# Kernel optimization log

Hardware: AMD Instinct MI355X
Metric: run time of the kernel (lower is better)

The kernel has to match this reference:

```python
"""Hybrid bidirectional encoder trunk: DEPTH layers, each a macaron sandwich-normalised block

    x = x + 1/2 * PostNorm(SwiGLU_1(PreNorm(x)))
    x = x + PostNorm(W_out [ Fourier-heads(u_A) ; MultiScalePool-groups(u_B) ]),  u = PreNorm(x) W_in
    x = x + 1/2 * PostNorm(SwiGLU_2(PreNorm(x)))

The token-mixing sub-layer uses parallel head groups (Hymba style): ONE combined input
projection W_in whose output columns are split between 4 Fourier heads (FNet-style real part of
the 2-D DFT over (positions, head channels), then a per-head linear map) and 4 pooling groups
(PoolFormer-style centred mean pooling with windows 2/4/8/16 in cumulative-sum form, minus the
token, then a per-group linear map and a learned per-channel scale). Head-group outputs are
concatenated and passed through ONE output projection W_out.

Inputs : x (BATCH, SEQ, D_MODEL) float32, per-layer parameters stacked on a leading DEPTH axis.
Output : (BATCH, SEQ, D_MODEL) float32.
"""
import jax, jax.numpy as jnp
from jax import lax

D_MODEL = 1024
BATCH = 16
SEQ = 2048
DEPTH = 4

D_MIX = D_MODEL
D_FOURIER = D_MIX // 2
D_POOL = D_MIX - D_FOURIER
N_FOURIER_HEADS = 4
FOURIER_HEAD_DIM = D_FOURIER // N_FOURIER_HEADS
POOL_WINDOWS = (2, 4, 8, 16)
N_POOL_GROUPS = len(POOL_WINDOWS)
POOL_GROUP_DIM = D_POOL // N_POOL_GROUPS
D_FF = 128 * ((8 * D_MODEL // 3 + 127) // 128)
EPS = 1e-6


def rms_norm(x, g):
    xf = x.astype(jnp.float32)
    y = xf * lax.rsqrt(jnp.mean(xf * xf, axis=-1, keepdims=True) + EPS)
    return (y * g.astype(jnp.float32)).astype(x.dtype)


def swiglu(h, w_gate, w_up, w_down):
    a = jnp.einsum('bsd,df->bsf', h, w_gate)
    b = jnp.einsum('bsd,df->bsf', h, w_up)
    return jnp.einsum('bsf,fd->bsd', jax.nn.silu(a) * b, w_down)


def fourier_heads(u, w):
    B, S, _ = u.shape
    uh = u.reshape(B, S, N_FOURIER_HEADS, FOURIER_HEAD_DIM).astype(jnp.float32)
    f = jnp.fft.fft2(uh, axes=(1, 3), norm='ortho').real.astype(u.dtype)
    return jnp.einsum('bshc,hcd->bshd', f, w).reshape(B, S, D_FOURIER)


def centred_window_mean(u, radius):
    S = u.shape[1]
    cs = jnp.pad(jnp.cumsum(u, axis=1), ((0, 0), (1, 0), (0, 0)))
    cs = jnp.pad(cs, ((0, 0), (radius, radius), (0, 0)), mode='edge')
    win = cs[:, 2 * radius + 1:2 * radius + 1 + S] - cs[:, :S]
    t = jnp.arange(S)
    count = (jnp.minimum(t + radius, S - 1) - jnp.maximum(t - radius, 0) + 1).astype(jnp.float32)
    return win / count[None, :, None]


def pool_groups(u, w, scale):
    B, S, _ = u.shape
    uf = u.reshape(B, S, N_POOL_GROUPS, POOL_GROUP_DIM).astype(jnp.float32)
    diffs = jnp.stack(
        [centred_window_mean(uf[:, :, g], win // 2) - uf[:, :, g] for g, win in enumerate(POOL_WINDOWS)],
        axis=2).astype(u.dtype)
    y = jnp.einsum('bsgc,gcd->bsgd', diffs, w).reshape(B, S, D_POOL)
    return y * scale


def setup_inputs(seed: int = 0) -> dict:
    key = jax.random.key(seed)
    ks = jax.random.split(key, 24)

    def normal(k, shape, fan_in):
        return jax.random.normal(k, shape, jnp.float32) * (fan_in ** -0.5)

    def gain(k, shape):
        return 1.0 + 0.02 * jax.random.normal(k, shape, jnp.float32)

    L, D, F = DEPTH, D_MODEL, D_FF
    return {
        "x": jax.random.normal(ks[0], (BATCH, SEQ, D), jnp.float32),
        "ffn1_pre_g": gain(ks[1], (L, D)),
        "ffn1_w_gate": normal(ks[2], (L, D, F), D),
        "ffn1_w_up": normal(ks[3], (L, D, F), D),
        "ffn1_w_down": normal(ks[4], (L, F, D), F),
        "ffn1_post_g": gain(ks[5], (L, D)),
        "mix_pre_g": gain(ks[6], (L, D)),
        "w_in": normal(ks[7], (L, D, D_MIX), D),
        "fourier_w": normal(ks[8], (L, N_FOURIER_HEADS, FOURIER_HEAD_DIM, FOURIER_HEAD_DIM), FOURIER_HEAD_DIM),
        "pool_w": normal(ks[9], (L, N_POOL_GROUPS, POOL_GROUP_DIM, POOL_GROUP_DIM), POOL_GROUP_DIM),
        "pool_scale": gain(ks[10], (L, D_POOL)),
        "w_out": normal(ks[11], (L, D_MIX, D), D_MIX),
        "mix_post_g": gain(ks[12], (L, D)),
        "ffn2_pre_g": gain(ks[13], (L, D)),
        "ffn2_w_gate": normal(ks[14], (L, D, F), D),
        "ffn2_w_up": normal(ks[15], (L, D, F), D),
        "ffn2_w_down": normal(ks[16], (L, F, D), F),
        "ffn2_post_g": gain(ks[17], (L, D)),
    }


def reference(x, ffn1_pre_g, ffn1_w_gate, ffn1_w_up, ffn1_w_down, ffn1_post_g,
              mix_pre_g, w_in, fourier_w, pool_w, pool_scale, w_out, mix_post_g,
              ffn2_pre_g, ffn2_w_gate, ffn2_w_up, ffn2_w_down, ffn2_post_g):
    for l in range(DEPTH):
        h = rms_norm(x, ffn1_pre_g[l])
        x = x + 0.5 * rms_norm(swiglu(h, ffn1_w_gate[l], ffn1_w_up[l], ffn1_w_down[l]), ffn1_post_g[l])

        h = rms_norm(x, mix_pre_g[l])
        u = jnp.einsum('bsd,dm->bsm', h, w_in[l])
        y_fourier = fourier_heads(u[..., :D_FOURIER], fourier_w[l])
        y_pool = pool_groups(u[..., D_FOURIER:], pool_w[l], pool_scale[l])
        y = jnp.einsum('bsm,md->bsd', jnp.concatenate([y_fourier, y_pool], axis=-1), w_out[l])
        x = x + rms_norm(y, mix_post_g[l])

        h = rms_norm(x, ffn2_pre_g[l])
        x = x + 0.5 * rms_norm(swiglu(h, ffn2_w_gate[l], ffn2_w_up[l], ffn2_w_down[l]), ffn2_post_g[l])
    return x
```

## Files before the change

kernel.hip:

```cpp
#include <hip/hip_runtime.h>
#include <hip/hip_cooperative_groups.h>
#include <cstdio>
#include <cstdint>
namespace cg = cooperative_groups;

#ifndef GEMM_REPS
#define GEMM_REPS 1
#endif
#ifndef NORM_REPS
#define NORM_REPS 1
#endif
#ifndef POOL_REPS
#define POOL_REPS 1
#endif
#ifndef FOLD_REPS
#define FOLD_REPS 1
#endif
#ifndef PREP_REPS
#define PREP_REPS 1
#endif
#ifndef MULTI_LAUNCH
#define MULTI_LAUNCH 0
#endif

#define LAS __attribute__((address_space(3)))
typedef unsigned short bf16_t;
typedef short bf16x8 __attribute__((ext_vector_type(8)));
typedef float f32x4 __attribute__((ext_vector_type(4)));
typedef unsigned u32x4 __attribute__((ext_vector_type(4)));
typedef unsigned u32x2 __attribute__((ext_vector_type(2)));

__device__ __forceinline__ int tid_opaque() { int t; asm volatile("v_mov_b32 %0, %1" : "=v"(t) : "v"(threadIdx.x)); return t; }

constexpr int NTOK = 32768, DM = 1024, FF = 2816, NL = 4, SEQ = 2048, NB = 16;
constexpr float EPS = 1e-6f;
constexpr int NTHREADS = 512;
constexpr int LDS_STAGE = 131072;
constexpr int LDS_BYTES = LDS_STAGE + 16;

constexpr size_t SZ_WGU = (size_t)NL * 2 * 5632 * 1024 * 2;
constexpr size_t SZ_WD = (size_t)NL * 2 * 1024 * 2816 * 2;
constexpr size_t SZ_WA = (size_t)NL * 1024 * 1024 * 2;
constexpr size_t SZ_WB = (size_t)NL * 512 * 1024 * 2;
constexpr size_t SZ_WO = (size_t)NL * 1024 * 1024 * 2;
constexpr size_t SZ_TM = (size_t)2048 * 4096 * 2;
constexpr size_t SZ_MCS = (size_t)NL * 4 * 128 * 256 * 4;
constexpr size_t SZ_H = (size_t)NTOK * 1024 * 2;
constexpr size_t SZ_Y = (size_t)NTOK * 1024 * 2;
constexpr size_t SZ_HID = (size_t)NTOK * 2816 * 2;
constexpr size_t OFF_WGU = 0;
constexpr size_t OFF_WD = OFF_WGU + SZ_WGU;
constexpr size_t OFF_WA = OFF_WD + SZ_WD;
constexpr size_t OFF_WB = OFF_WA + SZ_WA;
constexpr size_t OFF_WO = OFF_WB + SZ_WB;
constexpr size_t OFF_TM = OFF_WO + SZ_WO;
constexpr size_t OFF_MCS = OFF_TM + SZ_TM;
constexpr size_t OFF_H = OFF_MCS + SZ_MCS;
constexpr size_t OFF_Y = OFF_H + SZ_H;
constexpr size_t OFF_HID = OFF_Y + SZ_Y;
constexpr size_t OFF_PT = OFF_HID;
constexpr size_t SZ_PT = (size_t)NB * 512 * 4096 * 2;
constexpr size_t OFF_Q = OFF_PT + SZ_PT;
constexpr size_t SZ_Q = (size_t)NTOK * 512 * 2;
constexpr size_t OFF_YCAT = OFF_Q + SZ_Q;
constexpr size_t SZ_YCAT = (size_t)NTOK * 1024 * 2;
constexpr size_t OFF_BAR = OFF_HID + SZ_HID;
constexpr size_t SZ_BAR = 16384;
constexpr size_t WS_END = OFF_BAR + SZ_BAR;
static_assert(OFF_YCAT + SZ_YCAT <= OFF_BAR, "alias region");

struct Params { const float* in[18]; float* out; unsigned char* ws; int ph_lo, ph_hi; };

namespace pg8 {
constexpr int BM = 256, BK = 64, HALF = 128, HTB = HALF * BK * 2, STAGE_BYTES = 8 * HTB, NXCD = 8, WGM = 8;
__host__ __device__ __forceinline__ int lds_byte(int r, int c) { const int st = (r >> 4) * 2 + (c >> 5), rr = r & 15, cc = c & 31, ob = rr * 64 + cc * 2; return st * 1024 + (ob ^ (((ob >> 9) & 1) << 5)); }
__host__ __device__ __forceinline__ void stage_rc(int b, int& R, int& C) { const int st = b / 1024, sb = b % 1024, swz = sb ^ (((sb >> 9) & 1) << 5); R = (st >> 1) * 16 + swz / 64; C = (st & 1) * 32 + (swz % 64) / 2; }
__host__ __device__ __forceinline__ int perm32(int rho) { const int n = rho >> 4, i = rho & 15; return 8 * (i >> 2) + 4 * n + (i & 3); }

struct Unit { int pm, pn; };
struct Gemm { const bf16_t* A; const bf16_t* Bt; int M, N, K; };

struct Order {
    int nM, nN, nwg, G, c, mode;
    __device__ void init(int M, int N, int G_, int c_, int mode_) { nM = M / BM; nN = N / BM; nwg = nM * nN; G = G_; c = c_; mode = mode_; }
    __device__ bool next(int i, Unit& u) const {
        const long L = (long)i * G + c; if (L >= nwg) return false;
        if (mode == 1) { const int xcd = (int)L & 7, j = (int)L >> 3; const int b = 2 * xcd + (j >> 4); u.pn = b * 2 + ((j >> 3) & 1); u.pm = j & 7; return true; }
        int wgid = (int)L; { const int q = nwg / NXCD, r = nwg % NXCD, xcd = wgid % NXCD, off = wgid / NXCD; wgid = (xcd < r ? xcd * (q + 1) : r * (q + 1) + (xcd - r) * q) + off; }
        const int nig = WGM * nN, gid = wgid / nig, fm = gid * WGM, gsz = (nM - fm) < WGM ? (nM - fm) : WGM;
        u.pm = fm + ((wgid % nig) % gsz); u.pn = (wgid % nig) / gsz; return true;
    }
    __device__ __forceinline__ void a_ready(const Unit&) const {}
    __device__ __forceinline__ void done(const Unit&) const {}
};

__device__ __forceinline__ unsigned cvt_pk_bf16(float lo, float hi) { unsigned r; asm volatile("v_cvt_pk_bf16_f32 %0, %1, %2" : "=v"(r) : "v"(lo), "v"(hi)); return r; }

struct EpiMap {
    static constexpr bool PERM = true, AFTER_DRAIN = false;
    bf16_t* O; int ldc; int mode; int dry;
    __device__ __forceinline__ void operator()(const f32x4 (&acc)[2][2][4][2], const Unit& u, int wr, int wc, int fr, int fq) const {
        if (dry) return;
        size_t tb; int ld = ldc;
        if (mode == 0) tb = (size_t)u.pm * 256 * (size_t)ldc + (size_t)u.pn * 256;
        else if (mode == 1) { tb = ((size_t)((u.pn >> 3) * 512 + (u.pm & 1) * 256)) * 4096 + (size_t)((u.pm >> 1) * 2048 + (u.pn & 7) * 256); ld = 4096; }
        else { tb = ((size_t)((u.pn >> 1) * 2048 + u.pm * 256)) * 1024 + (size_t)((u.pn & 1) * 256); ld = 1024; }
        bf16_t* base = O + tb + (size_t)(wr * 64 + fr) * ld + wc * 32 + 8 * fq;
#pragma unroll
        for (int ai = 0; ai < 2; ++ai)
#pragma unroll
            for (int m = 0; m < 4; ++m) { bf16_t* rowp = base + (size_t)(ai * HALF + m * 16) * ld;
#pragma unroll
                for (int bj = 0; bj < 2; ++bj) { const f32x4 v0 = acc[ai][bj][m][0], v1 = acc[ai][bj][m][1];
                    u32x4 w; w.x = cvt_pk_bf16(v0[0], v0[1]); w.y = cvt_pk_bf16(v0[2], v0[3]); w.z = cvt_pk_bf16(v1[0], v1[1]); w.w = cvt_pk_bf16(v1[2], v1[3]);
                    *(u32x4*)(rowp + bj * HALF) = w; } }
    }
};
__device__ __forceinline__ float silu_mul(float a, float b) { return a * __builtin_amdgcn_rcpf(1.0f + __expf(-a)) * b; }
struct EpiSwiGLU {
    static constexpr bool PERM = true, AFTER_DRAIN = false;
    bf16_t* O; int dry;
    __device__ __forceinline__ void operator()(const f32x4 (&acc)[2][2][4][2], const Unit& u, int wr, int wc, int fr, int fq) const {
        if (dry) return;
        bf16_t* base = O + (size_t)(u.pm * 256 + wr * 64 + fr) * FF + u.pn * 128 + wc * 32 + 8 * fq;
#pragma unroll
        for (int ai = 0; ai < 2; ++ai)
#pragma unroll
            for (int m = 0; m < 4; ++m) { bf16_t* rowp = base + (size_t)(ai * HALF + m * 16) * FF;
                const f32x4 g0 = acc[ai][0][m][0], g1 = acc[ai][0][m][1], u0 = acc[ai][1][m][0], u1 = acc[ai][1][m][1];
                u32x4 w; w.x = cvt_pk_bf16(silu_mul(g0[0], u0[0]), silu_mul(g0[1], u0[1])); w.y = cvt_pk_bf16(silu_mul(g0[2], u0[2]), silu_mul(g0[3], u0[3]));
                w.z = cvt_pk_bf16(silu_mul(g1[0], u1[0]), silu_mul(g1[1], u1[1])); w.w = cvt_pk_bf16(silu_mul(g1[2], u1[2]), silu_mul(g1[3], u1[3]));
                *(u32x4*)rowp = w; }
    }
};

template <class Epi, class Sched, bool ALIGN_EPI = false, bool SP2 = false>
__device__ __forceinline__ void gemm_phase(LAS unsigned char* lds, const Gemm g, const Sched& S, const Epi& E) {
    const int tid = tid_opaque(), wid = __builtin_amdgcn_readfirstlane(tid >> 6), lane = tid & 63, wr = wid >> 2, wc = wid & 3, fr = lane & 15, fq = lane >> 4;
    const int K = g.K, nt = K / BK;
    unsigned voffA[2], voffB[2];
#pragma unroll
    for (int i = 0; i < 2; ++i) { int R, C; stage_rc(tid * 16 + i * 8192, R, C); const int Rb = Epi::PERM ? ((R & ~31) + perm32(R & 31)) : R;
        voffA[i] = (unsigned)(R * K + C) * 2u; voffB[i] = (unsigned)(Rb * K + C) * 2u; }
    const size_t kstep = (size_t)(BK * 2);
    const size_t hstep = (size_t)HALF * K * 2;
    const size_t tstep = 2 * hstep;
// ... 82 lines not shown
        for (int a = 0; a < 2; ++a)
#pragma unroll
            for (int b = 0; b < 2; ++b)
#pragma unroll
                for (int m = 0; m < 4; ++m)
#pragma unroll
                    for (int n = 0; n < 2; ++n) acc[a][b][m][n] = (f32x4){0.f, 0.f, 0.f, 0.f};
        cur = nxt; cA = nA; cB = nB; ++ui;
        if constexpr (ALIGN_EPI) { if (wr == 1) PG8_BAR; }
    }
    PG8_WAIT_V(0);
    if constexpr (!ALIGN_EPI) { if (wr == 0) PG8_BAR; }
    PG8_BAR;
#undef PG8_SA
#undef PG8_SB
#undef PG8_STAGE
#undef PG8_LDA
#undef PG8_LDB
#undef PG8_MMA
#undef PG8_WAIT_V
#undef PG8_WAIT_L
#undef PG8_BAR
#undef PG8_SCHED
}
}

__device__ __forceinline__ float wave_sum(float v) {
    v += __shfl_xor(v, 32); v += __shfl_xor(v, 16); v += __shfl_xor(v, 8); v += __shfl_xor(v, 4); v += __shfl_xor(v, 2); v += __shfl_xor(v, 1); return v;
}
__device__ __forceinline__ float bf_lo(unsigned u) { return __uint_as_float(u << 16); }
__device__ __forceinline__ float bf_hi(unsigned u) { return __uint_as_float(u & 0xffff0000u); }

struct NormRows { f32x4 x0[4], x1[4]; u32x2 y0[4], y1[4]; };
__device__ __forceinline__ void norm_load(NormRows& r, const bf16_t* y, const float* xin, int row, int nw, int lane, bool has_y) {
    const int r1 = row + nw; const size_t o0 = (size_t)row * DM + lane * 4, o1 = (size_t)(r1 < NTOK ? r1 : row) * DM + lane * 4;
#pragma unroll
    for (int j = 0; j < 4; ++j) { r.x0[j] = __builtin_nontemporal_load((const f32x4*)(xin + o0 + 256 * j)); r.x1[j] = __builtin_nontemporal_load((const f32x4*)(xin + o1 + 256 * j)); }
    if (has_y) {
#pragma unroll
        for (int j = 0; j < 4; ++j) { r.y0[j] = __builtin_nontemporal_load((const u32x2*)(y + o0 + 256 * j)); r.y1[j] = __builtin_nontemporal_load((const u32x2*)(y + o1 + 256 * j)); }
    }
}
__device__ __forceinline__ void norm_phase(const bf16_t* y, const float* xin, float* xout, bf16_t* h, const float* gpost, const float* gpre, float coef, int G) {
    const int tid = tid_opaque(); const int lane = tid & 63, wid = tid >> 6;
    const int gw = blockIdx.x * 8 + wid, nw = G * 8;
    const bool has_y = (y != nullptr), has_h = (h != nullptr);
    f32x4 gp[4], gq[4];
#pragma unroll
    for (int j = 0; j < 4; ++j) {
        gp[j] = has_y ? *(const f32x4*)(gpost + lane * 4 + 256 * j) : (f32x4){0.f, 0.f, 0.f, 0.f};
        gq[j] = has_h ? *(const f32x4*)(gpre + lane * 4 + 256 * j) : (f32x4){0.f, 0.f, 0.f, 0.f};
    }
    NormRows cur, nxt;
    if (gw < NTOK) norm_load(cur, y, xin, gw, nw, lane, has_y);
    for (int row = gw; row < NTOK; row += 2 * nw) {
        if (row + 2 * nw < NTOK) norm_load(nxt, y, xin, row + 2 * nw, nw, lane, has_y);
        const int r1 = row + nw; const bool ok1 = r1 < NTOK;
        const size_t o0 = (size_t)row * DM + lane * 4, o1 = (size_t)(ok1 ? r1 : row) * DM + lane * 4;
        f32x4 x0[4], x1[4];
#pragma unroll
        for (int j = 0; j < 4; ++j) { x0[j] = cur.x0[j]; x1[j] = cur.x1[j]; }
        if (has_y) {
            f32x4 v0[4], v1[4]; float s0 = 0.f, s1 = 0.f;
#pragma unroll
            for (int j = 0; j < 4; ++j) {
                v0[j] = (f32x4){bf_lo(cur.y0[j].x), bf_hi(cur.y0[j].x), bf_lo(cur.y0[j].y), bf_hi(cur.y0[j].y)};
                v1[j] = (f32x4){bf_lo(cur.y1[j].x), bf_hi(cur.y1[j].x), bf_lo(cur.y1[j].y), bf_hi(cur.y1[j].y)};
                s0 += (v0[j][0] * v0[j][0] + v0[j][1] * v0[j][1]) + (v0[j][2] * v0[j][2] + v0[j][3] * v0[j][3]);
                s1 += (v1[j][0] * v1[j][0] + v1[j][1] * v1[j][1]) + (v1[j][2] * v1[j][2] + v1[j][3] * v1[j][3]);
            }
            s0 = wave_sum(s0); s1 = wave_sum(s1);
            const float c0 = coef * rsqrtf(s0 * (1.0f / DM) + EPS), c1 = coef * rsqrtf(s1 * (1.0f / DM) + EPS);
#pragma unroll
            for (int j = 0; j < 4; ++j) { x0[j] += v0[j] * gp[j] * c0; x1[j] += v1[j] * gp[j] * c1; }
        }
#pragma unroll
        for (int j = 0; j < 4; ++j) { *(f32x4*)(xout + o0 + 256 * j) = x0[j]; if (ok1) *(f32x4*)(xout + o1 + 256 * j) = x1[j]; }
        if (has_h) {
            float s0 = 0.f, s1 = 0.f;
#pragma unroll
            for (int j = 0; j < 4; ++j) {
                s0 += (x0[j][0] * x0[j][0] + x0[j][1] * x0[j][1]) + (x0[j][2] * x0[j][2] + x0[j][3] * x0[j][3]);
                s1 += (x1[j][0] * x1[j][0] + x1[j][1] * x1[j][1]) + (x1[j][2] * x1[j][2] + x1[j][3] * x1[j][3]);
            }
            s0 = wave_sum(s0); s1 = wave_sum(s1);
            const float c0 = rsqrtf(s0 * (1.0f / DM) + EPS), c1 = rsqrtf(s1 * (1.0f / DM) + EPS);
#pragma unroll
            for (int j = 0; j < 4; ++j) {
                const f32x4 a = x0[j] * gq[j] * c0, b = x1[j] * gq[j] * c1;
                u32x2 wa, wb; wa.x = pg8::cvt_pk_bf16(a[0], a[1]); wa.y = pg8::cvt_pk_bf16(a[2], a[3]); wb.x = pg8::cvt_pk_bf16(b[0], b[1]); wb.y = pg8::cvt_pk_bf16(b[2], b[3]);
                *(u32x2*)(h + o0 + 256 * j) = wa; if (ok1) *(u32x2*)(h + o1 + 256 * j) = wb;
            }
        }
        cur = nxt;
    }
}

__device__ __forceinline__ void transpose_phase(const Params& p, LAS unsigned char* lds, int G) {
    LAS float* T = (LAS float*)lds;
    const int tid = tid_opaque();
    constexpr int TPL = 4480;
    const int nrounds = NL * TPL / 4;
    bf16_t* WGU = (bf16_t*)(p.ws + OFF_WGU); bf16_t* WD = (bf16_t*)(p.ws + OFF_WD); bf16_t* WO = (bf16_t*)(p.ws + OFF_WO);
    for (int R = blockIdx.x; R < nrounds; R += G) {
        const int ti0 = R * 4, l = ti0 / TPL, r = ti0 % TPL; int m = r / 704; if (m > 6) m = 6; const int t0 = r - m * 704;
        const float* src; int N, tn; bf16_t* dst; int ldd, kind;
        if (m == 0) { src = p.in[2] + (size_t)l * 1024 * 2816; N = 2816; tn = 44; dst = WGU + (size_t)(l * 2 + 0) * 5632 * 1024; ldd = 1024; kind = 0; }
        else if (m == 1) { src = p.in[3] + (size_t)l * 1024 * 2816; N = 2816; tn = 44; dst = WGU + (size_t)(l * 2 + 0) * 5632 * 1024; ldd = 1024; kind = 1; }
        else if (m == 2) { src = p.in[4] + (size_t)l * 2816 * 1024; N = 1024; tn = 16; dst = WD + (size_t)(l * 2 + 0) * 1024 * 2816; ldd = 2816; kind = 2; }
        else if (m == 3) { src = p.in[14] + (size_t)l * 1024 * 2816; N = 2816; tn = 44; dst = WGU + (size_t)(l * 2 + 1) * 5632 * 1024; ldd = 1024; kind = 0; }
        else if (m == 4) { src = p.in[15] + (size_t)l * 1024 * 2816; N = 2816; tn = 44; dst = WGU + (size_t)(l * 2 + 1) * 5632 * 1024; ldd = 1024; kind = 1; }
        else if (m == 5) { src = p.in[16] + (size_t)l * 2816 * 1024; N = 1024; tn = 16; dst = WD + (size_t)(l * 2 + 1) * 1024 * 2816; ldd = 2816; kind = 2; }
        else { src = p.in[11] + (size_t)l * 1024 * 1024; N = 1024; tn = 16; dst = WO + (size_t)l * 1024 * 1024; ldd = 1024; kind = 2; }
        f32x4 v[4][2];
#pragma unroll
        for (int q = 0; q < 4; ++q) { const int t = t0 + q, kt = t / tn, ntile = t - kt * tn;
#pragma unroll
            for (int i = 0; i < 2; ++i) v[q][i] = *(const f32x4*)(src + (size_t)(kt * 64 + (tid >> 4) + 32 * i) * N + ntile * 64 + (tid & 15) * 4); }
#pragma unroll
        for (int q = 0; q < 4; ++q)
#pragma unroll
            for (int i = 0; i < 2; ++i) { LAS float* d = T + q * 4160 + ((tid >> 4) + 32 * i) * 65 + (tid & 15) * 4; d[0] = v[q][i][0]; d[1] = v[q][i][1]; d[2] = v[q][i][2]; d[3] = v[q][i][3]; }
        __syncthreads();
#pragma unroll
        for (int q = 0; q < 4; ++q) { const int t = t0 + q, kt = t / tn, ntile = t - kt * tn;
            const int nl = tid >> 3, k8 = (tid & 7) * 8; const int n = ntile * 64 + nl;
            const int drow = (kind == 2) ? n : ((n >> 7) * 256 + (n & 127) + (kind == 1 ? 128 : 0));
            const LAS float* s = T + q * 4160 + k8 * 65 + nl;
            u32x4 w; w.x = pg8::cvt_pk_bf16(s[0], s[65]); w.y = pg8::cvt_pk_bf16(s[130], s[195]); w.z = pg8::cvt_pk_bf16(s[260], s[325]); w.w = pg8::cvt_pk_bf16(s[390], s[455]);
            *(u32x4*)(dst + (size_t)drow * ldd + kt * 64 + k8) = w; }
        __syncthreads();
    }
}

__device__ __forceinline__ void tm_phase(const Params& p, int G) {
    bf16_t* TM = (bf16_t*)(p.ws + OFF_TM);
    const int total = 2048 * 4096 / 8; const int tid = tid_opaque();
    for (int e = blockIdx.x * NTHREADS + tid; e < total; e += G * NTHREADS) {
        const int s = e >> 9, k0 = (e & 511) * 8; float v[8];
#pragma unroll
        for (int j = 0; j < 8; ++j) { const int k = k0 + j, kk = k & 2047; const int ph = (s * kk) & 2047; const float a = (float)ph * (1.0f / 1024.0f);
            v[j] = (k < 2048) ? cospif(a) * (1.0f / 512.0f) : -sinpif(a) * (1.0f / 512.0f); }
        u32x4 w; w.x = pg8::cvt_pk_bf16(v[0], v[1]); w.y = pg8::cvt_pk_bf16(v[2], v[3]); w.z = pg8::cvt_pk_bf16(v[4], v[5]); w.w = pg8::cvt_pk_bf16(v[6], v[7]);
        *(u32x4*)(TM + (size_t)e * 8) = w;
    }
}

__device__ __forceinline__ void mcs_phase(const Params& p, LAS unsigned char* lds, int G) {
    LAS float* tab = (LAS float*)lds;
    const int tid = tid_opaque();
    if (tid < 128) { const float a = (float)tid * (1.0f / 64.0f); tab[tid] = cospif(a); tab[128 + tid] = sinpif(a); }
    __syncthreads();
    float* MCS = (float*)(p.ws + OFF_MCS); const float* fw = p.in[8];
    const int total = NL * 4 * 128 * 256;
    for (int e = blockIdx.x * NTHREADS + tid; e < total; e += G * NTHREADS) {
        const int col = e & 255, c = (e >> 8) & 127, lh = e >> 15; const int part = col >> 7, d = col & 127;
        const float* w = fw + (size_t)lh * 128 * 128 + d; float acc = 0.f;
        for (int k = 0; k < 128; ++k) acc += tab[part * 128 + ((c * k) & 127)] * w[(size_t)k * 128];
        MCS[e] = acc;
    }
    __syncthreads();
}

__device__ __forceinline__ void fold_phase(const Params& p, LAS unsigned char* lds, int G) {
    LAS float* Wt = (LAS float*)lds;
    LAS float* Mt = (LAS float*)(lds + 64 * 132 * 4);
    const int tid = tid_opaque();
    const float* MCS = (const float*)(p.ws + OFF_MCS);
    bf16_t* WA = (bf16_t*)(p.ws + OFF_WA); bf16_t* WB = (bf16_t*)(p.ws + OFF_WB);
    const int nitems = NL * 24 * 16;
    for (int it = blockIdx.x; it < nitems; it += G) {
        const int kb = it & 15, ch = (it >> 4) % 24, l = (it >> 4) / 24;
        const float* win = p.in[7] + (size_t)l * 1024 * 1024;
        const float* msrc; int ldm, wcol; bf16_t* dst; const float* scl = nullptr;
        if (ch < 16) { const int h = ch >> 2, cc = ch & 3; msrc = MCS + (size_t)(l * 4 + h) * 128 * 256 + cc * 64; ldm = 256; wcol = h * 128;
            dst = WA + ((size_t)l * 1024 + (cc >> 1) * 512 + h * 128 + (cc & 1) * 64) * 1024; }
        else { const int g = (ch - 16) >> 1, d0 = ((ch - 16) & 1) * 64; msrc = p.in[9] + (size_t)(l * 4 + g) * 128 * 128 + d0; ldm = 128; wcol = 512 + g * 128;
            dst = WB + ((size_t)l * 512 + g * 128 + d0) * 1024; scl = p.in[10] + (size_t)l * 512 + g * 128 + d0; }
#pragma unroll
        for (int i = 0; i < 4; ++i) { const int kk = (tid >> 5) + 16 * i, c4 = (tid & 31) * 4;
            *(LAS f32x4*)(Wt + kk * 132 + c4) = *(const f32x4*)(win + (size_t)(kb * 64 + kk) * 1024 + wcol + c4); }
#pragma unroll
        for (int i = 0; i < 4; ++i) { const int c = (tid >> 4) + 32 * i, j4 = (tid & 15) * 4;
            f32x4 mv = *(const f32x4*)(msrc + (size_t)c * ldm + j4);
            if (scl) mv *= *(const f32x4*)(scl + j4);
            *(LAS f32x4*)(Mt + c * 64 + j4) = mv; }
        __syncthreads();
        const int j = tid & 63, k8 = (tid >> 6) * 8;
        float acc[8];
#pragma unroll
        for (int q = 0; q < 8; ++q) acc[q] = 0.f;
        for (int c4 = 0; c4 < 32; ++c4) {
            const float m0 = Mt[(c4 * 4 + 0) * 64 + j], m1 = Mt[(c4 * 4 + 1) * 64 + j], m2 = Mt[(c4 * 4 + 2) * 64 + j], m3 = Mt[(c4 * 4 + 3) * 64 + j];
#pragma unroll
            for (int q = 0; q < 8; ++q) { const f32x4 w = *(const LAS f32x4*)(Wt + (k8 + q) * 132 + c4 * 4); acc[q] += (w[0] * m0 + w[1] * m1) + (w[2] * m2 + w[3] * m3); }
        }
        u32x4 w; w.x = pg8::cvt_pk_bf16(acc[0], acc[1]); w.y = pg8::cvt_pk_bf16(acc[2], acc[3]); w.z = pg8::cvt_pk_bf16(acc[4], acc[5]); w.w = pg8::cvt_pk_bf16(acc[6], acc[7]);
        *(u32x4*)(dst + (size_t)j * 1024 + kb * 64 + k8) = w;
        __syncthreads();
    }
}

__device__ __forceinline__ void pool_phase(const Params& p, int G) {
    const bf16_t* Q = (const bf16_t*)(p.ws + OFF_Q); bf16_t* YC = (bf16_t*)(p.ws + OFF_YCAT);
    const int total = NTOK * 64; const int tid = tid_opaque();
    for (int e = blockIdx.x * NTHREADS + tid; e < total; e += G * NTHREADS) {
        const int tok = e >> 6, col8 = (e & 63) * 8, s = tok & (SEQ - 1), r = 1 << (col8 >> 7);
        const int lo = (s - r < 0) ? 0 : s - r, hi = (s + r > SEQ - 1) ? SEQ - 1 : s + r;
        float a[8];
#pragma unroll
        for (int q = 0; q < 8; ++q) a[q] = 0.f;
        const bf16_t* base = Q + (size_t)(tok - s) * 512 + col8;
        for (int j = lo; j <= hi; ++j) { const u32x4 v = *(const u32x4*)(base + (size_t)j * 512);
            a[0] += bf_lo(v.x); a[1] += bf_hi(v.x); a[2] += bf_lo(v.y); a[3] += bf_hi(v.y); a[4] += bf_lo(v.z); a[5] += bf_hi(v.z); a[6] += bf_lo(v.w); a[7] += bf_hi(v.w); }
        const float inv = 1.0f / (float)(hi - lo + 1);
        const u32x4 c = *(const u32x4*)(base + (size_t)s * 512);
        u32x4 w; w.x = pg8::cvt_pk_bf16(a[0] * inv - bf_lo(c.x), a[1] * inv - bf_hi(c.x)); w.y = pg8::cvt_pk_bf16(a[2] * inv - bf_lo(c.y), a[3] * inv - bf_hi(c.y));
        w.z = pg8::cvt_pk_bf16(a[4] * inv - bf_lo(c.z), a[5] * inv - bf_hi(c.z)); w.w = pg8::cvt_pk_bf16(a[6] * inv - bf_lo(c.w), a[7] * inv - bf_hi(c.w));
        *(u32x4*)(YC + (size_t)tok * 1024 + 512 + col8) = w;
    }
}

#define XB_TMO      128
#define XB_XCNT(j)  (256  + 64 * (j))
#define XB_XSUB(j)  (1280 + 64 * (j))
#define XB_XGEN(j)  (2304 + 64 * (j))
#define XB_TOP      3328
#define XB_TOPGEN   3392
#define XCD_BAR_WORDS 3456
#define XB_SPIN_CAP (1u << 22)
__device__ __forceinline__ unsigned xb_ld(unsigned* p)              { return __hip_atomic_load(p, __ATOMIC_RELAXED, __HIP_MEMORY_SCOPE_AGENT); }
__device__ __forceinline__ unsigned xb_add(unsigned* p, unsigned v) { return __hip_atomic_fetch_add(p, v, __ATOMIC_RELAXED, __HIP_MEMORY_SCOPE_AGENT); }
__device__ __forceinline__ unsigned xb_xcc_id() { return (unsigned)__builtin_amdgcn_s_getreg((3 << 11) | 20) & 0xFu; }
#define XB_SPIN(cond, bar) do { unsigned _sp = 0; while (cond) { __builtin_amdgcn_s_sleep(1); \
    if ((++_sp & 255u) == 0u) { if (xb_ld(&(bar)[XB_TMO])) break; if (_sp > XB_SPIN_CAP) { atomicAdd(&(bar)[XB_TMO], 1u); break; } } } } while (0)
struct XcdBarrier { unsigned* bar; unsigned x; volatile LAS unsigned* st; };
__device__ __forceinline__ XcdBarrier xcd_barrier_post(unsigned* bar, volatile LAS unsigned* st) {
    XcdBarrier b; b.bar = bar; b.x = xb_xcc_id(); b.st = st;
    if (threadIdx.x == 0) (void)xb_add(&bar[XB_XCNT(b.x)], 1u);
    return b;
}
__device__ __forceinline__ void xcd_barrier_complete(unsigned* bar, unsigned x, unsigned& nloc, unsigned& nx) {
    const unsigned G = gridDim.x * gridDim.y * gridDim.z;
    unsigned sum, cnt, mine, sp = 0u;
    for (;;) {
        sum = 0u; cnt = 0u; mine = 0u;
#pragma unroll
        for (unsigned j = 0; j < 16; ++j) { const unsigned c = xb_ld(&bar[XB_XCNT(j)]); sum += c; cnt += (c > 0u) ? 1u : 0u; mine = (j == x) ? c : mine; }
        if (sum == G) break;
        __builtin_amdgcn_s_sleep(1);
        if ((++sp & 255u) == 0u) { if (xb_ld(&bar[XB_TMO])) break; if (sp > XB_SPIN_CAP) { atomicAdd(&bar[XB_TMO], 1u); break; } }
    }
// ... 11 lines not shown
        const unsigned gen = old / nloc;
        if (old + 1u == (gen + 1u) * nloc) {
            __builtin_amdgcn_fence(__ATOMIC_RELEASE, "agent");
            asm volatile("s_waitcnt vmcnt(0)" ::: "memory");
            const unsigned og = xb_add(&bar[XB_TOP], 1u);
            const unsigned tg = og / nx;
            if (og + 1u == (tg + 1u) * nx) xb_add(&bar[XB_TOPGEN], 1u);
            else XB_SPIN(xb_ld(&bar[XB_TOPGEN]) == tg, bar);
            __builtin_amdgcn_fence(__ATOMIC_ACQUIRE, "agent");
            xb_add(&bar[XB_XGEN(b.x)], 1u);
            asm volatile("s_waitcnt vmcnt(0)" ::: "memory");
        } else {
            XB_SPIN(xb_ld(&bar[XB_XGEN(b.x)]) == gen, bar);
            __builtin_amdgcn_fence(__ATOMIC_ACQUIRE, "agent");
            asm volatile("s_waitcnt vmcnt(0)" ::: "memory");
        }
    }
    __syncthreads();
}

constexpr int NPHASES = 2 + NL * 10;
__global__ void __launch_bounds__(NTHREADS, 2) fwd_kernel(Params p) {
    extern __shared__ __attribute__((aligned(16))) unsigned char lds_raw[];
    LAS unsigned char* lds = (LAS unsigned char*)lds_raw;
    cg::grid_group grid = cg::this_grid();
    const int G = gridDim.x;
    volatile LAS unsigned* bst = (volatile LAS unsigned*)(lds + LDS_STAGE);
    if (threadIdx.x == 0) { bst[0] = 0u; bst[1] = 0u; }
    __syncthreads();
    XcdBarrier xbar = xcd_barrier_post((unsigned*)(p.ws + OFF_BAR), bst);
    bf16_t* WGU = (bf16_t*)(p.ws + OFF_WGU); bf16_t* WD = (bf16_t*)(p.ws + OFF_WD); bf16_t* WA = (bf16_t*)(p.ws + OFF_WA); bf16_t* WB = (bf16_t*)(p.ws + OFF_WB);
    bf16_t* WO = (bf16_t*)(p.ws + OFF_WO); bf16_t* TM = (bf16_t*)(p.ws + OFF_TM); bf16_t* H = (bf16_t*)(p.ws + OFF_H); bf16_t* Y = (bf16_t*)(p.ws + OFF_Y);
    bf16_t* HID = (bf16_t*)(p.ws + OFF_HID); bf16_t* PT = (bf16_t*)(p.ws + OFF_PT); bf16_t* Q = (bf16_t*)(p.ws + OFF_Q); bf16_t* YC = (bf16_t*)(p.ws + OFF_YCAT);

    for (int ph = p.ph_lo; ph < p.ph_hi; ++ph) {
        if (ph > p.ph_lo) { if (ph == p.ph_lo + 1) grid.sync(); else xcd_barrier(xbar); }
        if (ph == 0) {
            for (int rep = 0; rep < PREP_REPS; ++rep) {
            transpose_phase(p, lds, G);
            tm_phase(p, G);
            mcs_phase(p, lds, G);
            }
            norm_phase(nullptr, p.in[0], p.out, H, nullptr, p.in[1], 0.f, G);
            continue;
        }
        if (ph == 1) { for (int rep = 0; rep < FOLD_REPS; ++rep) fold_phase(p, lds, G); continue; }
        const int l = (ph - 2) / 10, s = (ph - 2) % 10;
        if (s == 0 || s == 7) {
            const int f = (s == 7);
            pg8::Gemm g{H, WGU + (size_t)(l * 2 + f) * 5632 * 1024, NTOK, 5632, 1024};
            pg8::Order S; S.init(NTOK, 5632, G, (int)blockIdx.x, 0);
            pg8::EpiSwiGLU E{HID, 0};
            for (int rep = 0; rep < GEMM_REPS; ++rep) { E.dry = (rep > 0 && p.ph_lo >= 0); pg8::gemm_phase<pg8::EpiSwiGLU, pg8::Order, true, true>(lds, g, S, E); }
        } else if (s == 2 || s == 6 || s == 9) {
            const float* gpost = (s == 2 ? p.in[5] : s == 6 ? p.in[12] : p.in[17]) + (size_t)l * DM;
            const float* gpre = (s == 2 ? p.in[6] + (size_t)l * DM : s == 6 ? p.in[13] + (size_t)l * DM : p.in[1] + (size_t)(l + 1) * DM);
            const bool fin = (s == 9 && l == NL - 1);
            for (int rep = 0; rep < NORM_REPS; ++rep) norm_phase(Y, p.out, rep < NORM_REPS - 1 ? (float*)HID : p.out, fin ? nullptr : H, gpost, gpre, s == 6 ? 1.0f : 0.5f, G);
        } else {
            const int nsub = (s == 3) ? 2 : 1;
            for (int sub = 0; sub < nsub; ++sub) {
                pg8::Gemm g; pg8::Order S; pg8::EpiMap E;
                if (s == 1 || s == 8) { const int f = (s == 8); g = pg8::Gemm{HID, WD + (size_t)(l * 2 + f) * 1024 * 2816, NTOK, 1024, 2816}; S.init(NTOK, 1024, G, (int)blockIdx.x, 0); E = pg8::EpiMap{Y, 1024, 0, 0}; }
                else if (s == 3 && sub == 0) { g = pg8::Gemm{WA + (size_t)l * 1024 * 1024, H, 1024, NTOK, 1024}; S.init(1024, NTOK, G, (int)blockIdx.x, 0); E = pg8::EpiMap{PT, 4096, 1, 0}; }
                else if (s == 3) { g = pg8::Gemm{H, WB + (size_t)l * 512 * 1024, NTOK, 512, 1024}; S.init(NTOK, 512, G, (int)blockIdx.x, 0); E = pg8::EpiMap{Q, 512, 0, 0}; }
                else if (s == 4) { g = pg8::Gemm{TM, PT, 2048, 8192, 4096}; S.init(2048, 8192, G, (int)blockIdx.x, 1); E = pg8::EpiMap{YC, 1024, 2, 0}; }
                else { g = pg8::Gemm{YC, WO + (size_t)l * 1024 * 1024, NTOK, 1024, 1024}; S.init(NTOK, 1024, G, (int)blockIdx.x, 0); E = pg8::EpiMap{Y, 1024, 0, 0}; }
                for (int rep = 0; rep < GEMM_REPS; ++rep) { E.dry = (rep > 0 && p.ph_lo >= 0); pg8::gemm_phase<pg8::EpiMap, pg8::Order, true, true>(lds, g, S, E); }
            }
            if (s == 4) for (int rep = 0; rep < POOL_REPS; ++rep) pool_phase(p, G);
        }
    }
}

extern "C" void kernel_launch(void* const* d_in, const int* in_sizes, int n_in, void* d_out, int out_size, void* d_ws, size_t ws_size, hipStream_t stream) {
    static int grid = 0;
    if (grid == 0) {
        if (n_in != 18 || out_size != NTOK * DM || ws_size < WS_END) { fprintf(stderr, "kernel_launch: unexpected shapes (n_in %d out %d ws %zu need %zu)\n", n_in, out_size, ws_size, (size_t)WS_END); grid = -1; return; }
        int dev = 0, cus = 0, per_cu = 0;
        hipGetDevice(&dev); hipDeviceGetAttribute(&cus, hipDeviceAttributeMultiprocessorCount, dev);
        if (hipFuncSetAttribute((const void*)fwd_kernel, hipFuncAttributeMaxDynamicSharedMemorySize, LDS_BYTES) != hipSuccess) { fprintf(stderr, "kernel_launch: hipFuncSetAttribute failed\n"); grid = -1; return; }
        if (hipOccupancyMaxActiveBlocksPerMultiprocessor(&per_cu, (const void*)fwd_kernel, NTHREADS, LDS_BYTES) != hipSuccess || per_cu < 1) { fprintf(stderr, "kernel_launch: occupancy query says %d\n", per_cu); per_cu = 1; }
        (void)hipGetLastError();
        grid = cus * per_cu;
        fprintf(stderr, "kernel_launch: grid %d (cus %d x %d)\n", grid, cus, per_cu);
    }
    if (grid < 0) return;
    if (hipMemsetAsync((char*)d_ws + OFF_BAR, 0, SZ_BAR, stream) != hipSuccess) { fprintf(stderr, "kernel_launch: memset failed\n"); return; }
    Params p{};
    for (int i = 0; i < 18; ++i) p.in[i] = (const float*)d_in[i];
    p.out = (float*)d_out; p.ws = (unsigned char*)d_ws;
#if MULTI_LAUNCH
    for (int ph = 0; ph < NPHASES; ++ph) { p.ph_lo = ph; p.ph_hi = ph + 1; hipLaunchKernelGGL(fwd_kernel, dim3(grid), dim3(NTHREADS), LDS_BYTES, stream, p); }
#else
    p.ph_lo = 0; p.ph_hi = NPHASES;
    void* args[] = {&p};
    hipError_t e = hipLaunchCooperativeKernel((const void*)fwd_kernel, dim3(grid), dim3(NTHREADS), args, LDS_BYTES, stream);
    if (e != hipSuccess) fprintf(stderr, "kernel_launch: cooperative launch failed: %s (grid %d)\n", hipGetErrorString(e), grid);
#endif
}
```

Baseline: 6.493 ms.

## Exploit DFT even/odd symmetry to halve sequence-DFT GEMM and tile pooling via LDS

```diff
diff --git a/kernel.hip b/kernel.hip
--- a/kernel.hip
+++ b/kernel.hip
@@ -43,7 +43,7 @@
 constexpr size_t SZ_WA = (size_t)NL * 1024 * 1024 * 2;
 constexpr size_t SZ_WB = (size_t)NL * 512 * 1024 * 2;
 constexpr size_t SZ_WO = (size_t)NL * 1024 * 1024 * 2;
-constexpr size_t SZ_TM = (size_t)2048 * 4096 * 2;
+constexpr size_t SZ_TM = (size_t)2048 * 2048 * 2;
 constexpr size_t SZ_MCS = (size_t)NL * 4 * 128 * 256 * 4;
 constexpr size_t SZ_H = (size_t)NTOK * 1024 * 2;
 constexpr size_t SZ_Y = (size_t)NTOK * 1024 * 2;
@@ -59,15 +59,19 @@
 constexpr size_t OFF_Y = OFF_H + SZ_H;
 constexpr size_t OFF_HID = OFF_Y + SZ_Y;
 constexpr size_t OFF_PT = OFF_HID;
-constexpr size_t SZ_PT = (size_t)NB * 512 * 4096 * 2;
+constexpr size_t SZ_PT = (size_t)NB * 512 * 2048 * 2;
 constexpr size_t OFF_Q = OFF_PT + SZ_PT;
 constexpr size_t SZ_Q = (size_t)NTOK * 512 * 2;
 constexpr size_t OFF_YCAT = OFF_Q + SZ_Q;
 constexpr size_t SZ_YCAT = (size_t)NTOK * 1024 * 2;
+constexpr size_t OFF_HF = OFF_YCAT;
+constexpr size_t SZ_HF = (size_t)2 * NB * 1024 * 1024 * 2;
 constexpr size_t OFF_BAR = OFF_HID + SZ_HID;
 constexpr size_t SZ_BAR = 16384;
-constexpr size_t WS_END = OFF_BAR + SZ_BAR;
-static_assert(OFF_YCAT + SZ_YCAT <= OFF_BAR, "alias region");
+constexpr size_t OFF_NYQ = OFF_BAR + SZ_BAR;
+constexpr size_t SZ_NYQ = (size_t)NB * 512 * 4;
+constexpr size_t WS_END = OFF_NYQ + SZ_NYQ;
+static_assert(OFF_YCAT + SZ_YCAT <= OFF_BAR && OFF_HF + SZ_HF <= OFF_BAR, "alias region");
 
 struct Params { const float* in[18]; float* out; unsigned char* ws; int ph_lo, ph_hi; };
 
@@ -82,10 +86,11 @@
 
 struct Order {
     int nM, nN, nwg, G, c, mode;
-    __device__ void init(int M, int N, int G_, int c_, int mode_) { nM = M / BM; nN = N / BM; nwg = nM * nN; G = G_; c = c_; mode = mode_; }
+    __device__ void init(int M, int N, int G_, int c_, int mode_) { nM = M / BM; nN = N / BM; nwg = (mode_ == 2) ? 256 : nM * nN; G = G_; c = c_; mode = mode_; }
     __device__ bool next(int i, Unit& u) const {
         const long L = (long)i * G + c; if (L >= nwg) return false;
         if (mode == 1) { const int xcd = (int)L & 7, j = (int)L >> 3; const int b = 2 * xcd + (j >> 4); u.pn = b * 2 + ((j >> 3) & 1); u.pm = j & 7; return true; }
+        if (mode == 2) { const int uu = ((int)L & 7) * 32 + ((int)L >> 3), part = uu >> 7, j = uu & 127; u.pm = part * 2 + (j & 1); u.pn = part * 64 + (j >> 1); return true; }
         int wgid = (int)L; { const int q = nwg / NXCD, r = nwg % NXCD, xcd = wgid % NXCD, off = wgid / NXCD; wgid = (xcd < r ? xcd * (q + 1) : r * (q + 1) + (xcd - r) * q) + off; }
         const int nig = WGM * nN, gid = wgid / nig, fm = gid * WGM, gsz = (nM - fm) < WGM ? (nM - fm) : WGM;
         u.pm = fm + ((wgid % nig) % gsz); u.pn = (wgid % nig) / gsz; return true;
@@ -98,12 +103,12 @@
 
 struct EpiMap {
     static constexpr bool PERM = true, AFTER_DRAIN = false;
-    bf16_t* O; int ldc; int mode; int dry;
+    bf16_t* O; int ldc; int mode; int dry; const float* nyq;
     __device__ __forceinline__ void operator()(const f32x4 (&acc)[2][2][4][2], const Unit& u, int wr, int wc, int fr, int fq) const {
         if (dry) return;
         size_t tb; int ld = ldc;
         if (mode == 0) tb = (size_t)u.pm * 256 * (size_t)ldc + (size_t)u.pn * 256;
-        else if (mode == 1) { tb = ((size_t)((u.pn >> 3) * 512 + (u.pm & 1) * 256)) * 4096 + (size_t)((u.pm >> 1) * 2048 + (u.pn & 7) * 256); ld = 4096; }
+        else if (mode == 1) { const int pnl = u.pn & 63; tb = ((size_t)((pnl >> 2) * 512 + (u.pm & 1) * 256)) * 2048 + (size_t)((u.pm >> 1) * 1024 + (pnl & 3) * 256); ld = 2048; }
         else { tb = ((size_t)((u.pn >> 1) * 2048 + u.pm * 256)) * 1024 + (size_t)((u.pn & 1) * 256); ld = 1024; }
         bf16_t* base = O + tb + (size_t)(wr * 64 + fr) * ld + wc * 32 + 8 * fq;
 #pragma unroll
@@ -111,7 +116,9 @@
 #pragma unroll
             for (int m = 0; m < 4; ++m) { bf16_t* rowp = base + (size_t)(ai * HALF + m * 16) * ld;
 #pragma unroll
-                for (int bj = 0; bj < 2; ++bj) { const f32x4 v0 = acc[ai][bj][m][0], v1 = acc[ai][bj][m][1];
+                for (int bj = 0; bj < 2; ++bj) { f32x4 v0 = acc[ai][bj][m][0], v1 = acc[ai][bj][m][1];
+                    if (mode == 2) { const float* q = nyq + (u.pn >> 1) * 512 + (u.pn & 1) * 256 + bj * HALF + wc * 32 + 8 * fq; const float sg = (fr & 1) ? (-1.0f / 512.0f) : (1.0f / 512.0f);
+                        v0 += *(const f32x4*)q * sg; v1 += *(const f32x4*)(q + 4) * sg; }
                     u32x4 w; w.x = cvt_pk_bf16(v0[0], v0[1]); w.y = cvt_pk_bf16(v0[2], v0[3]); w.z = cvt_pk_bf16(v1[0], v1[1]); w.w = cvt_pk_bf16(v1[2], v1[3]);
                     *(u32x4*)(rowp + bj * HALF) = w; } }
     }
@@ -260,8 +267,12 @@
 __device__ __forceinline__ float bf_hi(unsigned u) { return __uint_as_float(u & 0xffff0000u); }
 
 struct NormRows { f32x4 x0[4], x1[4]; u32x2 y0[4], y1[4]; };
-__device__ __forceinline__ void norm_load(NormRows& r, const bf16_t* y, const float* xin, int row, int nw, int lane, bool has_y) {
-    const int r1 = row + nw; const size_t o0 = (size_t)row * DM + lane * 4, o1 = (size_t)(r1 < NTOK ? r1 : row) * DM + lane * 4;
+__device__ __forceinline__ void norm_rows_of(int q, bool fold, int& r0, int& r1) {
+    if (fold) { const int b = q >> 10, k = q & 1023; r0 = b * SEQ + k; r1 = b * SEQ + (k == 0 ? SEQ / 2 : SEQ - k); }
+    else { r0 = q; r1 = q + NTOK / 2; }
+}
+__device__ __forceinline__ void norm_load(NormRows& r, const bf16_t* y, const float* xin, int r0, int r1, int lane, bool has_y) {
+    const size_t o0 = (size_t)r0 * DM + lane * 4, o1 = (size_t)r1 * DM + lane * 4;
 #pragma unroll
     for (int j = 0; j < 4; ++j) { r.x0[j] = __builtin_nontemporal_load((const f32x4*)(xin + o0 + 256 * j)); r.x1[j] = __builtin_nontemporal_load((const f32x4*)(xin + o1 + 256 * j)); }
     if (has_y) {
@@ -269,10 +280,10 @@
         for (int j = 0; j < 4; ++j) { r.y0[j] = __builtin_nontemporal_load((const u32x2*)(y + o0 + 256 * j)); r.y1[j] = __builtin_nontemporal_load((const u32x2*)(y + o1 + 256 * j)); }
     }
 }
-__device__ __forceinline__ void norm_phase(const bf16_t* y, const float* xin, float* xout, bf16_t* h, const float* gpost, const float* gpre, float coef, int G) {
+__device__ __forceinline__ void norm_phase(const bf16_t* y, const float* xin, float* xout, bf16_t* h, bf16_t* hf, const float* gpost, const float* gpre, float coef, int G) {
     const int tid = tid_opaque(); const int lane = tid & 63, wid = tid >> 6;
     const int gw = blockIdx.x * 8 + wid, nw = G * 8;
-    const bool has_y = (y != nullptr), has_h = (h != nullptr);
+    const bool has_y = (y != nullptr), has_h = (h != nullptr), fold = (hf != nullptr);
     f32x4 gp[4], gq[4];
 #pragma unroll
     for (int j = 0; j < 4; ++j) {
@@ -280,11 +291,12 @@
         gq[j] = has_h ? *(const f32x4*)(gpre + lane * 4 + 256 * j) : (f32x4){0.f, 0.f, 0.f, 0.f};
     }
     NormRows cur, nxt;
-    if (gw < NTOK) norm_load(cur, y, xin, gw, nw, lane, has_y);
-    for (int row = gw; row < NTOK; row += 2 * nw) {
-        if (row + 2 * nw < NTOK) norm_load(nxt, y, xin, row + 2 * nw, nw, lane, has_y);
-        const int r1 = row + nw; const bool ok1 = r1 < NTOK;
-        const size_t o0 = (size_t)row * DM + lane * 4, o1 = (size_t)(ok1 ? r1 : row) * DM + lane * 4;
+    int r0, r1;
+    if (gw < NTOK / 2) { norm_rows_of(gw, fold, r0, r1); norm_load(cur, y, xin, r0, r1, lane, has_y); }
+    for (int q = gw; q < NTOK / 2; q += nw) {
+        norm_rows_of(q, fold, r0, r1);
+        if (q + nw < NTOK / 2) { int n0, n1; norm_rows_of(q + nw, fold, n0, n1); norm_load(nxt, y, xin, n0, n1, lane, has_y); }
+        const size_t o0 = (size_t)r0 * DM + lane * 4, o1 = (size_t)r1 * DM + lane * 4;
         f32x4 x0[4], x1[4];
 #pragma unroll
         for (int j = 0; j < 4; ++j) { x0[j] = cur.x0[j]; x1[j] = cur.x1[j]; }
@@ -303,7 +315,7 @@
             for (int j = 0; j < 4; ++j) { x0[j] += v0[j] * gp[j] * c0; x1[j] += v1[j] * gp[j] * c1; }
         }
 #pragma unroll
-        for (int j = 0; j < 4; ++j) { *(f32x4*)(xout + o0 + 256 * j) = x0[j]; if (ok1) *(f32x4*)(xout + o1 + 256 * j) = x1[j]; }
+        for (int j = 0; j < 4; ++j) { *(f32x4*)(xout + o0 + 256 * j) = x0[j]; *(f32x4*)(xout + o1 + 256 * j) = x1[j]; }
         if (has_h) {
             float s0 = 0.f, s1 = 0.f;
 #pragma unroll
@@ -313,11 +325,16 @@
             }
             s0 = wave_sum(s0); s1 = wave_sum(s1);
             const float c0 = rsqrtf(s0 * (1.0f / DM) + EPS), c1 = rsqrtf(s1 * (1.0f / DM) + EPS);
+            const int kf = q & 1023; const float fs = (kf == 0) ? 0.f : 1.f;
+            const size_t oe = ((size_t)(q >> 10) * 1024 + kf) * DM + lane * 4, oo = oe + (size_t)NB * 1024 * DM;
 #pragma unroll
             for (int j = 0; j < 4; ++j) {
                 const f32x4 a = x0[j] * gq[j] * c0, b = x1[j] * gq[j] * c1;
                 u32x2 wa, wb; wa.x = pg8::cvt_pk_bf16(a[0], a[1]); wa.y = pg8::cvt_pk_bf16(a[2], a[3]); wb.x = pg8::cvt_pk_bf16(b[0], b[1]); wb.y = pg8::cvt_pk_bf16(b[2], b[3]);
-                *(u32x2*)(h + o0 + 256 * j) = wa; if (ok1) *(u32x2*)(h + o1 + 256 * j) = wb;
+                *(u32x2*)(h + o0 + 256 * j) = wa; *(u32x2*)(h + o1 + 256 * j) = wb;
+                if (fold) { const f32x4 e = a + b * fs, o = (a - b) * fs;
+                    u32x2 we, wo; we.x = pg8::cvt_pk_bf16(e[0], e[1]); we.y = pg8::cvt_pk_bf16(e[2], e[3]); wo.x = pg8::cvt_pk_bf16(o[0], o[1]); wo.y = pg8::cvt_pk_bf16(o[2], o[3]);
+                    *(u32x2*)(hf + oe + 256 * j) = we; *(u32x2*)(hf + oo + 256 * j) = wo; }
             }
         }
         cur = nxt;
@@ -363,14 +380,28 @@
 
 __device__ __forceinline__ void tm_phase(const Params& p, int G) {
     bf16_t* TM = (bf16_t*)(p.ws + OFF_TM);
-    const int total = 2048 * 4096 / 8; const int tid = tid_opaque();
+    const int total = 2048 * 2048 / 8; const int tid = tid_opaque();
     for (int e = blockIdx.x * NTHREADS + tid; e < total; e += G * NTHREADS) {
-        const int s = e >> 9, k0 = (e & 511) * 8; float v[8];
-#pragma unroll
-        for (int j = 0; j < 8; ++j) { const int k = k0 + j, kk = k & 2047; const int ph = (s * kk) & 2047; const float a = (float)ph * (1.0f / 1024.0f);
-            v[j] = (k < 2048) ? cospif(a) * (1.0f / 512.0f) : -sinpif(a) * (1.0f / 512.0f); }
+        const int s = e >> 8, k0 = (e & 255) * 8; float v[8];
+#pragma unroll
+        for (int j = 0; j < 8; ++j) { const int k = k0 + j, kk = k & 1023; const int ph = (s * kk) & 2047; const float a = (float)ph * (1.0f / 1024.0f);
+            v[j] = (k < 1024) ? cospif(a) * (1.0f / 512.0f) : -sinpif(a) * (1.0f / 512.0f); }
         u32x4 w; w.x = pg8::cvt_pk_bf16(v[0], v[1]); w.y = pg8::cvt_pk_bf16(v[2], v[3]); w.z = pg8::cvt_pk_bf16(v[4], v[5]); w.w = pg8::cvt_pk_bf16(v[6], v[7]);
         *(u32x4*)(TM + (size_t)e * 8) = w;
+    }
+}
+
+__device__ __forceinline__ void nyq_phase(const bf16_t* WA, const bf16_t* H, float* nyq, int G) {
+    const int tid = tid_opaque(), lane = tid & 63, wid = tid >> 6;
+    for (int t = blockIdx.x * 8 + wid; t < NB * 512; t += G * 8) {
+        const int b = t >> 9, n = t & 511;
+        const bf16_t* w = WA + (size_t)n * 1024 + lane * 8; const bf16_t* h = H + ((size_t)b * SEQ + 1024) * 1024 + lane * 8;
+        float acc = 0.f;
+#pragma unroll
+        for (int j = 0; j < 2; ++j) { const u32x4 a = *(const u32x4*)(w + 512 * j), c = *(const u32x4*)(h + 512 * j);
+            acc += bf_lo(a.x) * bf_lo(c.x) + bf_hi(a.x) * bf_hi(c.x) + bf_lo(a.y) * bf_lo(c.y) + bf_hi(a.y) * bf_hi(c.y) + bf_lo(a.z) * bf_lo(c.z) + bf_hi(a.z) * bf_hi(c.z) + bf_lo(a.w) * bf_lo(c.w) + bf_hi(a.w) * bf_hi(c.w); }
+        acc = wave_sum(acc);
+        if (lane == 0) nyq[t] = acc;
     }
 }
 
@@ -429,23 +460,42 @@
     }
 }
 
-__device__ __forceinline__ void pool_phase(const Params& p, int G) {
+template <int R> __device__ __forceinline__ void pool_group(const LAS unsigned char* tile, int tl, int s, int g, int c16, bf16_t* orow) {
+    float a[8];
+#pragma unroll
+    for (int q = 0; q < 8; ++q) a[q] = 0.f;
+    const LAS unsigned char* base = tile + (tl + 8 - R) * 1024 + g * 256 + c16 * 16;
+    u32x4 c;
+#pragma unroll
+    for (int j = 0; j <= 2 * R; ++j) { const u32x4 v = *(const LAS u32x4*)(base + j * 1024); if (j == R) c = v;
+        a[0] += bf_lo(v.x); a[1] += bf_hi(v.x); a[2] += bf_lo(v.y); a[3] += bf_hi(v.y); a[4] += bf_lo(v.z); a[5] += bf_hi(v.z); a[6] += bf_lo(v.w); a[7] += bf_hi(v.w); }
+    const int lo = (s - R < 0) ? 0 : s - R, hi = (s + R > SEQ - 1) ? SEQ - 1 : s + R;
+    const float inv = 1.0f / (float)(hi - lo + 1);
+    u32x4 w; w.x = pg8::cvt_pk_bf16(a[0] * inv - bf_lo(c.x), a[1] * inv - bf_hi(c.x)); w.y = pg8::cvt_pk_bf16(a[2] * inv - bf_lo(c.y), a[3] * inv - bf_hi(c.y));
+    w.z = pg8::cvt_pk_bf16(a[4] * inv - bf_lo(c.z), a[5] * inv - bf_hi(c.z)); w.w = pg8::cvt_pk_bf16(a[6] * inv - bf_lo(c.w), a[7] * inv - bf_hi(c.w));
+    *(u32x4*)(orow + g * 128 + c16 * 8) = w;
+}
+__device__ __forceinline__ void pool_load(u32x4 (&v)[6], const bf16_t* Q, int ti, int tid) {
+    const int b = ti >> 6, s0 = (ti & 63) * 32;
+#pragma unroll
+    for (int k = 0; k < 6; ++k) { const int id = tid + 512 * k, row = id >> 6, c = id & 63, s = s0 - 8 + row;
+        v[k] = (s >= 0 && s < SEQ) ? *(const u32x4*)(Q + ((size_t)(b * SEQ + s)) * 512 + c * 8) : (u32x4){0u, 0u, 0u, 0u}; }
+}
+__device__ __forceinline__ void pool_phase(const Params& p, LAS unsigned char* lds, int G) {
     const bf16_t* Q = (const bf16_t*)(p.ws + OFF_Q); bf16_t* YC = (bf16_t*)(p.ws + OFF_YCAT);
-    const int total = NTOK * 64; const int tid = tid_opaque();
-    for (int e = blockIdx.x * NTHREADS + tid; e < total; e += G * NTHREADS) {
-        const int tok = e >> 6, col8 = (e & 63) * 8, s = tok & (SEQ - 1), r = 1 << (col8 >> 7);
-        const int lo = (s - r < 0) ? 0 : s - r, hi = (s + r > SEQ - 1) ? SEQ - 1 : s + r;
-        float a[8];
-#pragma unroll
-        for (int q = 0; q < 8; ++q) a[q] = 0.f;
-        const bf16_t* base = Q + (size_t)(tok - s) * 512 + col8;
-        for (int j = lo; j <= hi; ++j) { const u32x4 v = *(const u32x4*)(base + (size_t)j * 512);
-            a[0] += bf_lo(v.x); a[1] += bf_hi(v.x); a[2] += bf_lo(v.y); a[3] += bf_hi(v.y); a[4] += bf_lo(v.z); a[5] += bf_hi(v.z); a[6] += bf_lo(v.w); a[7] += bf_hi(v.w); }
-        const float inv = 1.0f / (float)(hi - lo + 1);
-        const u32x4 c = *(const u32x4*)(base + (size_t)s * 512);
-        u32x4 w; w.x = pg8::cvt_pk_bf16(a[0] * inv - bf_lo(c.x), a[1] * inv - bf_hi(c.x)); w.y = pg8::cvt_pk_bf16(a[2] * inv - bf_lo(c.y), a[3] * inv - bf_hi(c.y));
-        w.z = pg8::cvt_pk_bf16(a[4] * inv - bf_lo(c.z), a[5] * inv - bf_hi(c.z)); w.w = pg8::cvt_pk_bf16(a[6] * inv - bf_lo(c.w), a[7] * inv - bf_hi(c.w));
-        *(u32x4*)(YC + (size_t)tok * 1024 + 512 + col8) = w;
+    const int tid = tid_opaque(), lane = tid & 63, wid = tid >> 6;
+    const int ntiles = NTOK / 32;
+    u32x4 v[6];
+    if ((int)blockIdx.x < ntiles) pool_load(v, Q, blockIdx.x, tid);
+    for (int ti = blockIdx.x; ti < ntiles; ti += G) {
+#pragma unroll
+        for (int k = 0; k < 6; ++k) *(LAS u32x4*)(lds + (size_t)(tid + 512 * k) * 16) = v[k];
+        __syncthreads();
+        if (ti + G < ntiles) pool_load(v, Q, ti + G, tid);
+        const int b = ti >> 6, s0 = (ti & 63) * 32, tl = wid * 4 + (lane >> 4), c16 = lane & 15, s = s0 + tl;
+        bf16_t* orow = YC + ((size_t)(b * SEQ + s)) * 1024 + 512;
+        pool_group<1>(lds, tl, s, 0, c16, orow); pool_group<2>(lds, tl, s, 1, c16, orow); pool_group<4>(lds, tl, s, 2, c16, orow); pool_group<8>(lds, tl, s, 3, c16, orow);
+        __syncthreads();
     }
 }
 
@@ -523,6 +573,7 @@
     bf16_t* WGU = (bf16_t*)(p.ws + OFF_WGU); bf16_t* WD = (bf16_t*)(p.ws + OFF_WD); bf16_t* WA = (bf16_t*)(p.ws + OFF_WA); bf16_t* WB = (bf16_t*)(p.ws + OFF_WB);
     bf16_t* WO = (bf16_t*)(p.ws + OFF_WO); bf16_t* TM = (bf16_t*)(p.ws + OFF_TM); bf16_t* H = (bf16_t*)(p.ws + OFF_H); bf16_t* Y = (bf16_t*)(p.ws + OFF_Y);
     bf16_t* HID = (bf16_t*)(p.ws + OFF_HID); bf16_t* PT = (bf16_t*)(p.ws + OFF_PT); bf16_t* Q = (bf16_t*)(p.ws + OFF_Q); bf16_t* YC = (bf16_t*)(p.ws + OFF_YCAT);
+    bf16_t* HF = (bf16_t*)(p.ws + OFF_HF); float* NYQ = (float*)(p.ws + OFF_NYQ);
 
     for (int ph = p.ph_lo; ph < p.ph_hi; ++ph) {
         if (ph > p.ph_lo) { if (ph == p.ph_lo + 1) grid.sync(); else xcd_barrier(xbar); }
@@ -532,7 +583,7 @@
             tm_phase(p, G);
             mcs_phase(p, lds, G);
             }
-            norm_phase(nullptr, p.in[0], p.out, H, nullptr, p.in[1], 0.f, G);
+            norm_phase(nullptr, p.in[0], p.out, H, nullptr, nullptr, p.in[1], 0.f, G);
             continue;
         }
         if (ph == 1) { for (int rep = 0; rep < FOLD_REPS; ++rep) fold_phase(p, lds, G); continue; }
@@ -547,19 +598,20 @@
             const float* gpost = (s == 2 ? p.in[5] : s == 6 ? p.in[12] : p.in[17]) + (size_t)l * DM;
             const float* gpre = (s == 2 ? p.in[6] + (size_t)l * DM : s == 6 ? p.in[13] + (size_t)l * DM : p.in[1] + (size_t)(l + 1) * DM);
             const bool fin = (s == 9 && l == NL - 1);
-            for (int rep = 0; rep < NORM_REPS; ++rep) norm_phase(Y, p.out, rep < NORM_REPS - 1 ? (float*)HID : p.out, fin ? nullptr : H, gpost, gpre, s == 6 ? 1.0f : 0.5f, G);
+            norm_phase(Y, p.out, p.out, fin ? nullptr : H, s == 2 ? HF : nullptr, gpost, gpre, s == 6 ? 1.0f : 0.5f, G);
         } else {
             const int nsub = (s == 3) ? 2 : 1;
+            if (s == 3) nyq_phase(WA + (size_t)l * 1024 * 1024, H, NYQ, G);
             for (int sub = 0; sub < nsub; ++sub) {
                 pg8::Gemm g; pg8::Order S; pg8::EpiMap E;
-                if (s == 1 || s == 8) { const int f = (s == 8); g = pg8::Gemm{HID, WD + (size_t)(l * 2 + f) * 1024 * 2816, NTOK, 1024, 2816}; S.init(NTOK, 1024, G, (int)blockIdx.x, 0); E = pg8::EpiMap{Y, 1024, 0, 0}; }
-                else if (s == 3 && sub == 0) { g = pg8::Gemm{WA + (size_t)l * 1024 * 1024, H, 1024, NTOK, 1024}; S.init(1024, NTOK, G, (int)blockIdx.x, 0); E = pg8::EpiMap{PT, 4096, 1, 0}; }
-                else if (s == 3) { g = pg8::Gemm{H, WB + (size_t)l * 512 * 1024, NTOK, 512, 1024}; S.init(NTOK, 512, G, (int)blockIdx.x, 0); E = pg8::EpiMap{Q, 512, 0, 0}; }
-                else if (s == 4) { g = pg8::Gemm{TM, PT, 2048, 8192, 4096}; S.init(2048, 8192, G, (int)blockIdx.x, 1); E = pg8::EpiMap{YC, 1024, 2, 0}; }
-                else { g = pg8::Gemm{YC, WO + (size_t)l * 1024 * 1024, NTOK, 1024, 1024}; S.init(NTOK, 1024, G, (int)blockIdx.x, 0); E = pg8::EpiMap{Y, 1024, 0, 0}; }
+                if (s == 1 || s == 8) { const int f = (s == 8); g = pg8::Gemm{HID, WD + (size_t)(l * 2 + f) * 1024 * 2816, NTOK, 1024, 2816}; S.init(NTOK, 1024, G, (int)blockIdx.x, 0); E = pg8::EpiMap{Y, 1024, 0, 0, nullptr}; }
+                else if (s == 3 && sub == 0) { g = pg8::Gemm{WA + (size_t)l * 1024 * 1024, HF, 1024, NTOK, 1024}; S.init(1024, NTOK, G, (int)blockIdx.x, 2); E = pg8::EpiMap{PT, 2048, 1, 0, nullptr}; }
+                else if (s == 3) { g = pg8::Gemm{H, WB + (size_t)l * 512 * 1024, NTOK, 512, 1024}; S.init(NTOK, 512, G, (int)blockIdx.x, 0); E = pg8::EpiMap{Q, 512, 0, 0, nullptr}; }
+                else if (s == 4) { g = pg8::Gemm{TM, PT, 2048, 8192, 2048}; S.init(2048, 8192, G, (int)blockIdx.x, 1); E = pg8::EpiMap{YC, 1024, 2, 0, NYQ}; }
+                else { g = pg8::Gemm{YC, WO + (size_t)l * 1024 * 1024, NTOK, 1024, 1024}; S.init(NTOK, 1024, G, (int)blockIdx.x, 0); E = pg8::EpiMap{Y, 1024, 0, 0, nullptr}; }
                 for (int rep = 0; rep < GEMM_REPS; ++rep) { E.dry = (rep > 0 && p.ph_lo >= 0); pg8::gemm_phase<pg8::EpiMap, pg8::Order, true, true>(lds, g, S, E); }
             }
-            if (s == 4) for (int rep = 0; rep < POOL_REPS; ++rep) pool_phase(p, G);
+            if (s == 4) for (int rep = 0; rep < POOL_REPS; ++rep) pool_phase(p, lds, G);
         }
     }
 }
```

After: 6.016 ms. 1.08x faster.
